# Performance work log

Measured on AMD Instinct MI355X. Metric: run time of the kernel, lower is better.

The kernel has to match this reference:

```python
import math
import jax, jax.numpy as jnp
from jax import lax
import numpy as np

D_MODEL = 1024
BATCH = 8
SEQ = 2048
DEPTH = 2

HEAD_DIM = 64
BLOCK = 128
WINDOW = 128
GRID_W = 64
A_HEADS = 6
A_KV_HEADS = 2
B_HEADS = 6
B_KV_HEADS = 2
C_HEADS = 6
C_V_DIM = 2 * HEAD_DIM
X_HEADS = 4
MEM_LEN = 256
REL_HEADS = 6
REL_BUCKETS = 32
REL_MAX_DIST = 128
ROPE_THETA = 10000.0
EPS = 1e-6
NEG_INF = -1e30
N_EVEN = (DEPTH + 1) // 2
N_ODD = DEPTH // 2

EVEN_MIX = (A_HEADS + B_HEADS + X_HEADS) * HEAD_DIM
ODD_MIX = C_HEADS * C_V_DIM + X_HEADS * HEAD_DIM
EVEN_SPLITS = (A_HEADS * HEAD_DIM, A_KV_HEADS * HEAD_DIM, A_KV_HEADS * HEAD_DIM,
               B_HEADS * HEAD_DIM, B_KV_HEADS * HEAD_DIM, B_KV_HEADS * HEAD_DIM,
               X_HEADS * HEAD_DIM, EVEN_MIX)
ODD_SPLITS = (C_HEADS * HEAD_DIM, C_HEADS * HEAD_DIM, C_HEADS * HEAD_DIM, C_HEADS * HEAD_DIM,
              C_HEADS * C_V_DIM, X_HEADS * HEAD_DIM, ODD_MIX)
EVEN_IN = sum(EVEN_SPLITS)
ODD_IN = sum(ODD_SPLITS)


def _split(t, sizes):
    idx = [int(s) for s in np.cumsum(sizes)[:-1]]
    return jnp.split(t, idx, axis=-1)


def rmsnorm(x, g):
    xf = x.astype(jnp.float32)
    y = xf * lax.rsqrt(jnp.mean(xf * xf, axis=-1, keepdims=True) + EPS)
    return (y * g.astype(jnp.float32)).astype(x.dtype)


def t5_bucket(rel):
    nb = REL_BUCKETS // 2
    max_exact = nb // 2
    ret = jnp.where(rel > 0, nb, 0)
    n = jnp.abs(rel)
    nf = jnp.maximum(n, 1).astype(jnp.float32)
    large = max_exact + (jnp.log(nf / max_exact) / math.log(REL_MAX_DIST / max_exact)
                         * (nb - max_exact)).astype(jnp.int32)
    large = jnp.minimum(large, nb - 1)
    return ret + jnp.where(n < max_exact, n, large)


def rel_bias_lookup(table, rel):
    return jnp.moveaxis(table[t5_bucket(rel)], -1, 0).astype(jnp.float32)


def windowed_gqa_sink(q, k, v, sink, table):
    Bn, S, H, D = q.shape
    KVH = k.shape[2]
    G = H // KVH
    nb = S // BLOCK
    pad = ((0, 0), (WINDOW, WINDOW), (0, 0), (0, 0))
    kp = jnp.pad(k, pad).reshape(Bn, nb + 2, BLOCK, KVH, D)
    vp = jnp.pad(v, pad).reshape(Bn, nb + 2, BLOCK, KVH, D)
    kw = jnp.concatenate([kp[:, :-2], kp[:, 1:-1], kp[:, 2:]], axis=2)
    vw = jnp.concatenate([vp[:, :-2], vp[:, 1:-1], vp[:, 2:]], axis=2)
    qb = q.reshape(Bn, nb, BLOCK, KVH, G, D)
    logits = jnp.einsum("bnqkgd,bnskd->bnkgqs", qb, kw).astype(jnp.float32) * (D ** -0.5)
    a = jnp.arange(BLOCK)[:, None]
    c = jnp.arange(3 * BLOCK)[None, :]
    rel = c - BLOCK - a
    bias = rel_bias_lookup(table, rel).reshape(KVH, G, BLOCK, 3 * BLOCK)
    kpos = jnp.arange(nb)[:, None] * BLOCK - BLOCK + c
    valid = ((jnp.abs(rel) <= WINDOW)[None]
             & (kpos >= 0)[:, None, :] & (kpos < S)[:, None, :])
    logits = jnp.where(valid[None, :, None, None], logits + bias, NEG_INF)
    sink_col = jnp.broadcast_to(sink.astype(jnp.float32).reshape(1, 1, KVH, G, 1, 1),
                                logits.shape[:-1] + (1,))
    p = jax.nn.softmax(jnp.concatenate([logits, sink_col], axis=-1), axis=-1)[..., :-1]
    out = jnp.einsum("bnkgqs,bnskd->bnqkgd", p.astype(v.dtype), vw)
    return out.reshape(Bn, S, H, D)


def axial_rope_tables(S):
    rows = S // GRID_W
    row = jnp.broadcast_to(jnp.arange(rows)[:, None], (rows, GRID_W)).reshape(-1)
    col = jnp.broadcast_to(jnp.arange(GRID_W)[None, :], (rows, GRID_W)).reshape(-1)
    half = HEAD_DIM // 2
    inv = 1.0 / (ROPE_THETA ** (jnp.arange(0, half, 2, dtype=jnp.float32) / half))
    ang = jnp.concatenate([row.astype(jnp.float32)[:, None] * inv,
                           col.astype(jnp.float32)[:, None] * inv], axis=-1)
    return jnp.cos(ang), jnp.sin(ang)


def apply_axial_rope(x, cos, sin):
    Bn, S, H, D = x.shape
    quarter = D // 4
    xr = x.astype(jnp.float32).reshape(Bn, S, H, 2, 2, quarter)
    x1, x2 = xr[..., 0, :], xr[..., 1, :]
    c = cos.reshape(S, 2, quarter)[None, :, None]
    s = sin.reshape(S, 2, quarter)[None, :, None]
    out = jnp.stack([x1 * c - x2 * s, x1 * s + x2 * c], axis=-2)
    return out.reshape(Bn, S, H, D).astype(x.dtype)


def dense_gqa_blocked(q, k, v):
    Bn, S, H, D = q.shape
    KVH = k.shape[2]
    G = H // KVH
    nb = S // BLOCK
    qb = q.reshape(Bn, nb, BLOCK, KVH, G, D).transpose(1, 0, 2, 3, 4, 5)

    def blk(qi):
        s = jnp.einsum("bqkgd,bskd->bkgqs", qi, k).astype(jnp.float32) * (D ** -0.5)
        p = jax.nn.softmax(s, axis=-1)
        return jnp.einsum("bkgqs,bskd->bqkgd", p.astype(v.dtype), v)

    out = lax.map(blk, qb)
    return out.transpose(1, 0, 2, 3, 4, 5).reshape(Bn, S, H, D)


def diff_attention_blocked(q1, q2, k1, k2, v, lam, table):
    Bn, S, H, D = q1.shape
    nb = S // BLOCK
    qb = jnp.stack([q1, q2], 0).reshape(2, Bn, nb, BLOCK, H, D).transpose(2, 0, 1, 3, 4, 5)
    kk = jnp.stack([k1, k2], 0)
    kpos = jnp.arange(S)

    def blk(args):
        n, qi = args
        s = jnp.einsum("ibqhd,ibshd->ibhqs", qi, kk).astype(jnp.float32) * (D ** -0.5)
        rel = kpos[None, :] - (n * BLOCK + jnp.arange(BLOCK))[:, None]
        p = jax.nn.softmax(s + rel_bias_lookup(table, rel)[None, None], axis=-1)
        w = p[0] - lam * p[1]
        return jnp.einsum("bhqs,bshe->bqhe", w.astype(v.dtype), v)

    out = lax.map(blk, (jnp.arange(nb), qb))
    return out.transpose(1, 0, 2, 3, 4).reshape(Bn, S, H, v.shape[-1])


def memory_cross_attention(q, mem_n, w_mem_kv):
    Bn, M, _ = mem_n.shape
    mk, mv = jnp.split(mem_n @ w_mem_kv, 2, axis=-1)
    mk = mk.reshape(Bn, M, X_HEADS, HEAD_DIM)
    mv = mv.reshape(Bn, M, X_HEADS, HEAD_DIM)
    s = jnp.einsum("bshd,bmhd->bhsm", q, mk).astype(jnp.float32) * (HEAD_DIM ** -0.5)
    p = jax.nn.softmax(s, axis=-1)
    return jnp.einsum("bhsm,bmhd->bshd", p.astype(mv.dtype), mv)


def even_layer(x, mem_n, table, norm_g, w_in, sink, q_norm, k_norm, w_mem_kv, w_out):
    Bn, S, _ = x.shape
    h = rmsnorm(x, norm_g)
    aq, ak, av, bq, bk, bv, xq, gate = _split(h @ w_in, EVEN_SPLITS)
    heads = lambda t, n: t.reshape(Bn, S, n, HEAD_DIM)
    y_a = windowed_gqa_sink(heads(aq, A_HEADS), heads(ak, A_KV_HEADS), heads(av, A_KV_HEADS),
                            sink, table)
    cos, sin = axial_rope_tables(S)
    qb = apply_axial_rope(rmsnorm(heads(bq, B_HEADS), q_norm), cos, sin)
    kb = apply_axial_rope(rmsnorm(heads(bk, B_KV_HEADS), k_norm), cos, sin)
    y_b = dense_gqa_blocked(qb, kb, heads(bv, B_KV_HEADS))
    y_x = memory_cross_attention(heads(xq, X_HEADS), mem_n, w_mem_kv)
    y = jnp.concatenate([y_a.reshape(Bn, S, -1), y_b.reshape(Bn, S, -1),
                         y_x.reshape(Bn, S, -1)], axis=-1) * jax.nn.silu(gate)
    return x + y @ w_out


def odd_layer(x, mem_n, table, norm_g, w_in, lq1, lk1, lq2, lk2, subln_g, w_mem_kv, w_out,
              lam_init):
    Bn, S, _ = x.shape
    h = rmsnorm(x, norm_g)
    q1, q2, k1, k2, v, xq, gate = _split(h @ w_in, ODD_SPLITS)
    heads = lambda t, n, d: t.reshape(Bn, S, n, d)
    lam = (jnp.exp(jnp.sum(lq1.astype(jnp.float32) * lk1.astype(jnp.float32)))
           - jnp.exp(jnp.sum(lq2.astype(jnp.float32) * lk2.astype(jnp.float32))) + lam_init)
    y_c = diff_attention_blocked(heads(q1, C_HEADS, HEAD_DIM), heads(q2, C_HEADS, HEAD_DIM),
                                 heads(k1, C_HEADS, HEAD_DIM), heads(k2, C_HEADS, HEAD_DIM),
                                 heads(v, C_HEADS, C_V_DIM), lam, table)
    y_c = rmsnorm(y_c, subln_g) * (1.0 - lam_init)
    y_x = memory_cross_attention(heads(xq, X_HEADS, HEAD_DIM), mem_n, w_mem_kv)
    y = jnp.concatenate([y_c.reshape(Bn, S, -1), y_x.reshape(Bn, S, -1)], axis=-1) \
        * jax.nn.silu(gate)
    return x + y @ w_out


def setup_inputs(seed: int = 0) -> dict:
    key = jax.random.key(seed)
    ks = jax.random.split(key, 21)
    f32 = jnp.float32
    nrm = lambda k, shape, s: jax.random.normal(k, shape, f32) * s
    gain = lambda k, shape: 1.0 + 0.02 * jax.random.normal(k, shape, f32)
    dinv = D_MODEL ** -0.5
    return {
        "x": nrm(ks[0], (BATCH, SEQ, D_MODEL), 1.0),
        "mem": nrm(ks[1], (BATCH, MEM_LEN, D_MODEL), 1.0),
        "rel_bias": nrm(ks[2], (REL_BUCKETS, REL_HEADS), 0.5),
        "mem_norm": gain(ks[3], (D_MODEL,)),
        "final_norm": gain(ks[4], (D_MODEL,)),
        "even_norm": gain(ks[5], (N_EVEN, D_MODEL)),
        "even_w_in": nrm(ks[6], (N_EVEN, D_MODEL, EVEN_IN), dinv),
        "even_sink": nrm(ks[7], (N_EVEN, A_HEADS), 1.0),
        "even_q_norm": gain(ks[8], (N_EVEN, HEAD_DIM)),
        "even_k_norm": gain(ks[9], (N_EVEN, HEAD_DIM)),
        "even_w_mem_kv": nrm(ks[10], (N_EVEN, D_MODEL, 2 * X_HEADS * HEAD_DIM), dinv),
        "even_w_out": nrm(ks[11], (N_EVEN, EVEN_MIX, D_MODEL), EVEN_MIX ** -0.5),
        "odd_norm": gain(ks[12], (N_ODD, D_MODEL)),
        "odd_w_in": nrm(ks[13], (N_ODD, D_MODEL, ODD_IN), dinv),
        "odd_lambda_q1": nrm(ks[14], (N_ODD, HEAD_DIM), 0.1),
        "odd_lambda_k1": nrm(ks[15], (N_ODD, HEAD_DIM), 0.1),
        "odd_lambda_q2": nrm(ks[16], (N_ODD, HEAD_DIM), 0.1),
        "odd_lambda_k2": nrm(ks[17], (N_ODD, HEAD_DIM), 0.1),
        "odd_subln": gain(ks[18], (N_ODD, C_V_DIM)),
        "odd_w_mem_kv": nrm(ks[19], (N_ODD, D_MODEL, 2 * X_HEADS * HEAD_DIM), dinv),
        "odd_w_out": nrm(ks[20], (N_ODD, ODD_MIX, D_MODEL), ODD_MIX ** -0.5),
    }


def reference(x, mem, rel_bias, mem_norm, final_norm, even_norm, even_w_in, even_sink,
              even_q_norm, even_k_norm, even_w_mem_kv, even_w_out, odd_norm, odd_w_in,
              odd_lambda_q1, odd_lambda_k1, odd_lambda_q2, odd_lambda_k2, odd_subln,
              odd_w_mem_kv, odd_w_out):
    mem_n = rmsnorm(mem, mem_norm)
    h = x
    for i in range(DEPTH):
        j = i // 2
        if i % 2 == 0:
            h = even_layer(h, mem_n, rel_bias, even_norm[j], even_w_in[j], even_sink[j],
                           even_q_norm[j], even_k_norm[j], even_w_mem_kv[j], even_w_out[j])
        else:
            lam_init = 0.8 - 0.6 * math.exp(-0.3 * i)
            h = odd_layer(h, mem_n, rel_bias, odd_norm[j], odd_w_in[j], odd_lambda_q1[j],
                          odd_lambda_k1[j], odd_lambda_q2[j], odd_lambda_k2[j], odd_subln[j],
                          odd_w_mem_kv[j], odd_w_out[j], lam_init)
    return rmsnorm(h, final_norm)
```

## Files before the change

kernel.hip:

```cpp
#include <hip/hip_runtime.h>
#include <cstdio>
#include <cstdint>
namespace pg8 {
#define PG8_LAS __attribute__((address_space(3)))
typedef unsigned short bf16_t;
typedef short bf16x8 __attribute__((ext_vector_type(8)));
typedef float f32x4 __attribute__((ext_vector_type(4)));
typedef unsigned u32x4 __attribute__((ext_vector_type(4)));
constexpr int BM = 256, BK = 64, HALF = 128, HTB = HALF * BK * 2  , STAGE_BYTES = 8 * HTB, NXCD = 8, WGM = 8;

__host__ __device__ __forceinline__ int lds_byte(int r, int c) { const int st = (r >> 4) * 2 + (c >> 5), rr = r & 15, cc = c & 31, ob = rr * 64 + cc * 2; return st * 1024 + (ob ^ (((ob >> 9) & 1) << 5)); }
__host__ __device__ __forceinline__ void stage_rc(int b, int& R, int& C) { const int st = b / 1024, sb = b % 1024, swz = sb ^ (((sb >> 9) & 1) << 5); R = (st >> 1) * 16 + swz / 64; C = (st & 1) * 32 + (swz % 64) / 2; }
__host__ __device__ __forceinline__ int perm32(int rho) { const int n = rho >> 4, i = rho & 15; return 8 * (i >> 2) + 4 * n + (i & 3); }

struct Unit { int pm, pn; };
struct Gemm { const bf16_t* A; const bf16_t* Bt; int M, N, K; };

struct StaticOrder {
    int nM, nN, nwg, G, c;
    __host__ __device__ void init(int M, int N, int G_, int c_) { nM = M / BM; nN = N / BM; nwg = nM * nN; G = G_; c = c_; }
    __host__ __device__ bool next(int i, Unit& u) const {
        const long L = (long)i * G + c; if (L >= nwg) return false;
        int wgid = (int)L; { const int q = nwg / NXCD, r = nwg % NXCD, xcd = wgid % NXCD, off = wgid / NXCD; wgid = (xcd < r ? xcd * (q + 1) : r * (q + 1) + (xcd - r) * q) + off; }
        const int nig = WGM * nN, gid = wgid / nig, fm = gid * WGM, gsz = (nM - fm) < WGM ? (nM - fm) : WGM;
// ... 47 lines not shown
struct ProjOrder {
    int nM, nN, nwg, ntot, G, c, pm_x, pn_x;
    __device__ void init(int M, int N, int G_, int c_, int extra, int pmx, int pnx) { nM = M / BM; nN = N / BM; nwg = nM * nN; ntot = nwg + extra; G = G_; c = c_; pm_x = pmx; pn_x = pnx; }
    __device__ bool next(int i, Unit& u) const {
        const long L = (long)i * G + c; if (L >= ntot) return false;
        if (L >= nwg) { const int k = (int)L - nwg; u.pm = pm_x + (k & 7); u.pn = pn_x + (k >> 3); return true; }
        int wgid = (int)L; { const int q = nwg / NXCD, r = nwg % NXCD, xcd = wgid % NXCD, off = wgid / NXCD; wgid = (xcd < r ? xcd * (q + 1) : r * (q + 1) + (xcd - r) * q) + off; }
        const int nig = WGM * nN, gid = wgid / nig, fm = gid * WGM, gsz = (nM - fm) < WGM ? (nM - fm) : WGM;
        u.pm = fm + ((wgid % nig) % gsz); u.pn = (wgid % nig) / gsz; return true;
    }
    __device__ __forceinline__ void a_ready(const Unit&) const {}
    __device__ __forceinline__ void done(const Unit&) const {}
};
template <class Epi, class Sched, bool ALIGN_EPI = false, bool SP2 = false>
__device__ __forceinline__ void gemm_phase(PG8_LAS unsigned char* lds, const Gemm g, const Sched& S, const Epi& E) {
    const int tid = threadIdx.x, wid = __builtin_amdgcn_readfirstlane(tid >> 6), lane = tid & 63, wr = wid >> 2, wc = wid & 3, fr = lane & 15, fq = lane >> 4;
    const int K = g.K, nt = K / BK;
    unsigned voffA[2], voffB[2];
#pragma unroll
    for (int i = 0; i < 2; ++i) { int R, C; stage_rc(tid * 16 + i * 8192, R, C); const int Rb = Epi::PERM ? ((R & ~31) + perm32(R & 31)) : R;
        voffA[i] = (unsigned)(R * K + C) * 2u; voffB[i] = (unsigned)(Rb * K + C) * 2u; }
    const size_t kstep = (size_t)(BK * 2);
    const size_t hstep = (size_t)HALF * K * 2;
    const size_t tstep = 2 * hstep;
    const unsigned ldsw = (unsigned)wid * 1024u;
    const int aoff = lds_byte(wr * 64 + fr, fq * 8), boff = lds_byte(wc * 32 + fr, fq * 8);
#define PG8_SA(b, h) (((b) * 2 + (h)) * HTB)
#define PG8_SB(b, h) ((4 + (b) * 2 + (h)) * HTB)
#define PG8_STAGE(bufoff, gbase, voff) do { _Pragma("unroll") for (int _i = 0; _i < 2; ++_i) \
        __builtin_amdgcn_global_load_lds((const unsigned*)((const char*)(gbase) + (voff)[_i]), (PG8_LAS unsigned*)(lds + (bufoff) + ldsw + _i * 8192), 16, 0, 0); } while (0)
#define PG8_LDA(dst, b, h) do { _Pragma("unroll") for (int m = 0; m < 4; ++m) _Pragma("unroll") for (int k = 0; k < 2; ++k) dst[m][k] = *(const PG8_LAS bf16x8*)(lds + PG8_SA(b, h) + aoff + m * 2048 + k * 1024); } while (0)
// ... 88 lines not shown
    if constexpr (Epi::AFTER_DRAIN) { E.fused(acc, cur, wr, wc, fr, fq, lds, wid, lane); S.done(cur); }
#undef PG8_SA
#undef PG8_SB
#undef PG8_STAGE
#undef PG8_LDA
#undef PG8_LDB
#undef PG8_MMA
#undef PG8_WAIT_V
#undef PG8_WAIT_L
#undef PG8_BAR
#undef PG8_SCHED
}
}

namespace att {
using bf16x8 = __attribute__((ext_vector_type(8))) short;
using s16x4 = __attribute__((ext_vector_type(4))) short;
using f32x16 = __attribute__((ext_vector_type(16))) float;
using u32x4 = __attribute__((ext_vector_type(4))) unsigned;
typedef unsigned short bf16_t;
#define ATT_LAS __attribute__((address_space(3)))
typedef ATT_LAS const char* lds_cptr;
typedef short v4i16_t __attribute__((ext_vector_type(4)));
constexpr float LOG2E = 1.4426950408889634f;
constexpr float C2 = 0.125f * LOG2E;
constexpr int LDS_WS = 98304, LDS_TAB = 100352, LDS_OST = 49152, LDS_END = 116736;
constexpr float THR = 8.0f;

__device__ __forceinline__ int crow(int r, int hi) { return (r & 3) + 8 * (r >> 2) + 4 * hi; }
__device__ __forceinline__ void glds16(const void* gsrc, unsigned lds_dst) { unsigned keep;
// ... 16 lines not shown
    const int b = n < 8 ? n : (n < 12 ? 8 : (n < 16 ? 9 : (n < 23 ? 10 : (n < 32 ? 11 : (n < 46 ? 12 : (n < 64 ? 13 : (n < 91 ? 14 : 15)))))));
    return b + (rel > 0 ? 16 : 0); }

struct UnitD {
    const bf16_t* Q; const bf16_t* Q2;
    const bf16_t* K; const bf16_t* K2; const bf16_t* V;
    bf16_t* O; const bf16_t* G;
    int qp, kp, op, gp;
    int t_lo, t_hi;
    int q0;
    int head; float sink2;
};

#define ATT_WAIT_BAR(N) asm volatile("s_waitcnt vmcnt(" #N ") lgkmcnt(0)\n\ts_barrier" ::: "memory")
#define ATT_MFMA(a, b, c) __builtin_amdgcn_mfma_f32_32x32x16_bf16(a, b, c, 0, 0, 0)

template <int MODE>
__device__ __forceinline__ void attn_unit(const UnitD& d, char* lds, const float* __restrict__ relb, const float* __restrict__ subg, float lam, float sub_scale) {
    constexpr int DV = (MODE == 3) ? 128 : 64, ND0 = DV / 32, SLOTB = (MODE == 3) ? 32768 : 16384, VOFF = (MODE == 3) ? 16384 : 8192;
    constexpr bool HASBIAS = (MODE == 0 || MODE == 3); constexpr int TOFF = (MODE == 3) ? 2048 : 512;
    int tid = threadIdx.x; asm volatile("" : "+v"(tid));
    const int lane = tid & 63, r32 = lane & 31, hi = lane >> 5; const int wid = __builtin_amdgcn_readfirstlane(tid >> 6);
    const int qblk = (MODE == 3) ? (wid & 3) : wid, stream = (MODE == 3) ? (wid >> 2) : 0;
    const unsigned lds0 = (unsigned)(uintptr_t)lds;
    const lds_cptr l3 = (lds_cptr)lds;
    ATT_LAS float* wsf = (ATT_LAS float*)(l3 + LDS_WS) + wid * 64;
    ATT_LAS float* tab = (ATT_LAS float*)(l3 + LDS_TAB);
    const bf16_t* ksrc = d.K + (long)lane * d.kp + wid * 8;
    const bf16_t* k2src = (MODE == 3) ? d.K2 + (long)lane * d.kp + wid * 8 : nullptr;
    const bf16_t* vsrc = d.V + (long)(16 * (wid & 3) + (lane >> 2)) * d.kp + (wid >> 2) * 32 + (lane & 3) * 8;
    const unsigned kdst = lds0 + wid * 1024, vdst = lds0 + VOFF + wid * 1024;
    const long tstep = (long)64 * d.kp;
#define ATT_DMA(t, slot) do { const unsigned so_ = (unsigned)(slot); \
        glds16(ksrc + (long)(t) * tstep, (unsigned)__builtin_amdgcn_readfirstlane(kdst + so_)); \
        if (MODE == 3) glds16(k2src + (long)(t) * tstep, (unsigned)__builtin_amdgcn_readfirstlane(kdst + 8192u + so_)); \
        glds16(vsrc + (long)(t) * tstep, (unsigned)__builtin_amdgcn_readfirstlane(vdst + so_)); \
        if (MODE == 3) glds16(vsrc + (long)(t) * tstep + 64, (unsigned)__builtin_amdgcn_readfirstlane(vdst + 8192u + so_)); } while (0)
    const int t_lo = d.t_lo, t_hi = d.t_hi;
    ATT_DMA(t_lo, 0);
    if (t_lo + 1 <= t_hi) ATT_DMA(t_lo + 1, SLOTB);
    const bf16_t* Qw = ((MODE == 3 && stream == 1) ? d.Q2 : d.Q) + (long)(qblk * 32 + r32) * d.qp + hi * 8;
    bf16x8 qr[4];
#pragma unroll
    for (int d0 = 0; d0 < 4; ++d0) qr[d0] = *reinterpret_cast<const bf16x8*>(Qw + d0 * 16);
    if (HASBIAS) {
        if (MODE == 3) { for (int i = tid; i < 4096; i += 512) { const int rel = i - 2048; tab[i] = relb[t5_bucket(rel) * 6 + d.head] * LOG2E; } }
        else { for (int i = tid; i < 1024; i += 512) { const int rel = i - 512; const int ar = rel < 0 ? -rel : rel; tab[i] = (ar <= 128) ? relb[t5_bucket(rel) * 6 + d.head] * LOG2E : -1e30f; } }
    }
    const int q0w = d.q0 + qblk * 32;
    int tw_lo = t_lo, tw_hi = t_hi;
    if (MODE == 0) { const int a = (q0w + 1024 - 128) / 64 - 16, b = (q0w + 159) / 64; tw_lo = a > t_lo ? a : t_lo; tw_hi = b < t_hi ? b : t_hi; }
    float mhat = 0.f, l_reg = 0.f; f32x16 o[ND0];
#pragma unroll
    for (int i = 0; i < ND0; ++i) o[i] = f32x16{};
    f32x16 negm = f32x16{};
    bool first = true;
    const lds_cptr kp0 = l3 + stream * 8192 + hi * 1024 + r32 * 16;
    const lds_cptr vp0 = l3 + VOFF + ((lane >> 4) & 1) * 32 + (lane & 3) * 8 + (4 * hi + ((lane & 15) >> 2)) * 64;
    int slot = 0;
    for (int t = t_lo; t <= t_hi; ++t) {
        if (t + 1 <= t_hi) { if (MODE == 3) ATT_WAIT_BAR(4); else ATT_WAIT_BAR(2); } else ATT_WAIT_BAR(0);
        if (t + 2 <= t_hi) { const int s2 = (slot >= SLOTB) ? slot - SLOTB : slot + 2 * SLOTB; ATT_DMA(t + 2, s2); }
        if (t >= tw_lo && t <= tw_hi) {
            f32x16 p0, p1;
// ... 36 lines not shown
            const u32x4 pw3 = {cvtpk(p1[8], p1[9]), cvtpk(p1[10], p1[11]), cvtpk(p1[12], p1[13]), cvtpk(p1[14], p1[15])};
            const lds_cptr vb = vp0 + slot;
#pragma unroll
            for (int d0 = 0; d0 < ND0; ++d0) {
                if (ND0 > 2) asm volatile("" ::: "memory");
#define ATT_VF(ks) ({ const s16x4 lo_ = vtr(vb + d0 * 4096 + (ks) * 1024), hi_ = vtr(vb + d0 * 4096 + (ks) * 1024 + 512); (bf16x8){lo_[0], lo_[1], lo_[2], lo_[3], hi_[0], hi_[1], hi_[2], hi_[3]}; })
                o[d0] = ATT_MFMA(__builtin_bit_cast(bf16x8, pw0), ATT_VF(0), o[d0]);
                o[d0] = ATT_MFMA(__builtin_bit_cast(bf16x8, pw1), ATT_VF(1), o[d0]);
                o[d0] = ATT_MFMA(__builtin_bit_cast(bf16x8, pw2), ATT_VF(2), o[d0]);
                o[d0] = ATT_MFMA(__builtin_bit_cast(bf16x8, pw3), ATT_VF(3), o[d0]);
#undef ATT_VF
            }
        }
        slot = (slot == 2 * SLOTB) ? 0 : slot + SLOTB;
    }
    int lane_e = lane; asm volatile("" : "+v"(lane_e));
    l_reg = halfsum(l_reg);
    if (MODE != 3) {
        if (hi == 0) wsf[32 + r32] = l_reg;
        asm volatile("s_waitcnt lgkmcnt(0)" ::: "memory");
        ATT_LAS bf16_t* stg = (ATT_LAS bf16_t*)(l3 + LDS_OST) + wid * 2048;
#pragma unroll
        for (int r = 0; r < 16; ++r) { const int orow = crow(r, hi); const float rl = __builtin_amdgcn_rcpf(wsf[32 + orow]);
#pragma unroll
            for (int d0 = 0; d0 < 2; ++d0) { const unsigned w = cvtpk(o[d0][r] * rl, 0.f); stg[orow * 64 + d0 * 32 + r32] = (bf16_t)(w & 0xffffu); } }
        asm volatile("s_waitcnt lgkmcnt(0)" ::: "memory");
        bf16_t* Ow = d.O + (long)(qblk * 32) * d.op; const bf16_t* Gw = d.G + (long)(qblk * 32) * d.gp;
#pragma unroll
        for (int i = 0; i < 4; ++i) { const int row = i * 8 + (lane_e >> 3), ch = lane_e & 7;
            const u32x4 v = *(const ATT_LAS u32x4*)(stg + row * 64 + ch * 8); const u32x4 g = *(const u32x4*)(Gw + (long)row * d.gp + ch * 8);
            u32x4 w; w.x = cvtpk(bflo(v.x) * bflo(g.x), bfhi(v.x) * bfhi(g.x)); w.y = cvtpk(bflo(v.y) * bflo(g.y), bfhi(v.y) * bfhi(g.y));
            w.z = cvtpk(bflo(v.z) * bflo(g.z), bfhi(v.z) * bfhi(g.z)); w.w = cvtpk(bflo(v.w) * bflo(g.w), bfhi(v.w) * bfhi(g.w));
            *(u32x4*)(Ow + (long)row * d.op + ch * 8) = w; }
        asm volatile("s_waitcnt vmcnt(0) lgkmcnt(0)\n\ts_barrier" ::: "memory");
    } else {
        asm volatile("s_waitcnt vmcnt(0) lgkmcnt(0)\n\ts_barrier" ::: "memory");
        ATT_LAS float* X = (ATT_LAS float*)l3 + qblk * 4096;
        if (hi == 0) wsf[32 + r32] = (stream == 0) ? __builtin_amdgcn_rcpf(l_reg) : lam * __builtin_amdgcn_rcpf(l_reg);
        asm volatile("s_waitcnt lgkmcnt(0)" ::: "memory");
#pragma unroll
        for (int r = 0; r < 16; ++r) { const float fr = wsf[32 + crow(r, hi)];
#pragma unroll
            for (int i = 0; i < ND0; ++i) o[i][r] *= fr; }
        if (stream == 1) {
#pragma unroll
            for (int i = 0; i < ND0; ++i)
#pragma unroll
                for (int r = 0; r < 16; ++r) X[(i * 16 + r) * 64 + lane] = o[i][r];
        }
        asm volatile("s_waitcnt lgkmcnt(0)\n\ts_barrier" ::: "memory");
        if (stream == 0) {
            float ss[16];
#pragma unroll
            for (int r = 0; r < 16; ++r) ss[r] = 0.f;
#pragma unroll
            for (int i = 0; i < ND0; ++i)
// ... 7 lines not shown
                ss[r] = __builtin_amdgcn_rsqf(ss[r] * (1.0f / 128.0f) + 1e-6f) * sub_scale; }
            ATT_LAS bf16_t* stg = (ATT_LAS bf16_t*)X;
#pragma unroll
            for (int i = 0; i < ND0; ++i) { const float gsub = subg[i * 32 + r32];
#pragma unroll
                for (int r = 0; r < 16; ++r) { const unsigned w = cvtpk(o[i][r] * ss[r] * gsub, 0.f); stg[crow(r, hi) * 128 + i * 32 + r32] = (bf16_t)(w & 0xffffu); } }
            asm volatile("s_waitcnt lgkmcnt(0)" ::: "memory");
            bf16_t* Ow = d.O + (long)(qblk * 32) * d.op; const bf16_t* Gw = d.G + (long)(qblk * 32) * d.gp;
#pragma unroll
            for (int i = 0; i < 8; ++i) { const int piece = i * 64 + lane_e, row = piece >> 4, ch = piece & 15;
                const u32x4 v = *(const ATT_LAS u32x4*)(stg + row * 128 + ch * 8); const u32x4 g = *(const u32x4*)(Gw + (long)row * d.gp + ch * 8);
                u32x4 w; w.x = cvtpk(bflo(v.x) * bflo(g.x), bfhi(v.x) * bfhi(g.x)); w.y = cvtpk(bflo(v.y) * bflo(g.y), bfhi(v.y) * bfhi(g.y));
                w.z = cvtpk(bflo(v.z) * bflo(g.z), bfhi(v.z) * bfhi(g.z)); w.w = cvtpk(bflo(v.w) * bflo(g.w), bfhi(v.w) * bfhi(g.w));
                *(u32x4*)(Ow + (long)row * d.op + ch * 8) = w; }
        }
        asm volatile("s_waitcnt vmcnt(0) lgkmcnt(0)\n\ts_barrier" ::: "memory");
    }
#undef ATT_DMA
}
}

constexpr int NWAVES = 8;
#ifndef MK_ONE_LAUNCH
#define MK_ONE_LAUNCH 1
#endif
constexpr int NPHASE = 10;

constexpr int BATCH = 8, SEQ = 2048, D = 1024, MEM = 256;
constexpr int M = BATCH * SEQ;
constexpr int MM = BATCH * MEM;
constexpr int N0 = 2560, N1 = 3584;
constexpr float EPS = 1e-6f;
constexpr float LAM_INIT = 0.35550906759096934f;
// ... 194 lines not shown
    const float* lq1 = args.in[14]; const float* lk1 = args.in[15]; const float* lq2 = args.in[16]; const float* lk2 = args.in[17]; const float* odd_subln = args.in[18];
    const float* odd_wmkv = args.in[19]; const float* odd_wout = args.in[20];
    float* out = args.out;
    bf16* W0t = (bf16*)(ws + WS_W0); bf16* Wmt = (bf16*)(ws + WS_WM); bf16* Wo0t = (bf16*)(ws + WS_WO0); bf16* W1t = (bf16*)(ws + WS_W1); bf16* Wo1t = (bf16*)(ws + WS_WO1);
    bf16* XN = (bf16*)(ws + WS_XN); bf16* MN = (bf16*)(ws + WS_MN); bf16* MKV = (bf16*)(ws + WS_MKV); bf16* Y = (bf16*)(ws + WS_Y); bf16* PR = (bf16*)(ws + WS_PR);

    for (int u = F.tid; u < (LDS_BYTES - LDSCTL_OFF) / 4; u += NWAVES * 64) ((LAS unsigned*)(F.lds + LDSCTL_OFF))[u] = 0u;
    __syncthreads();
    XcdBarrier bar; bar.bar = (unsigned*)(F.ctl + CW_BAR); bar.x = 0; bar.st = nullptr;
    const int lo = args.ph_lo, hi = args.ph_hi;
    if (hi - lo > 1) bar = xcd_barrier_post((unsigned*)(F.ctl + CW_BAR), F.MISC + 8);
#ifndef PH_MASK
#define PH_MASK 0x3ff
#endif
#define IN(k) (((PH_MASK >> (k)) & 1) && lo <= (k) && (k) < hi)
#define SEAM(k) do { if (IN(k) && IN((k) + 1)) xcd_barrier(bar); } while (0)
    const int gw = F.vcu * NWAVES + F.wave, NGW = F.G * NWAVES;

    if (IN(0)) {
        LAS float* scr = (LAS float*)(F.lds + RING_OFF + F.wave * 16384);
        constexpr int I_W0 = 16 * (N0 / 32), I_MK = 16 * (512 / 32), I_WO = 16 * (D / 32), I_W1 = 16 * (N1 / 32);
        constexpr int NITEMS = I_W0 + 2 * I_MK + 2 * I_WO + I_W1;
        for (int it = gw; it < NITEMS; it += NGW) {
            int r = it;
            if (r < I_W0) { p0_transpose_item(even_w_in, D, N0, W0t, 0, scr, r, F.lane); continue; } r -= I_W0;
            if (r < I_MK) { p0_transpose_item(even_wmkv, D, 512, Wmt, 0, scr, r, F.lane); continue; } r -= I_MK;
            if (r < I_MK) { p0_transpose_item(odd_wmkv, D, 512, Wmt, 512, scr, r, F.lane); continue; } r -= I_MK;
            if (r < I_WO) { p0_transpose_item(even_wout, D, D, Wo0t, 0, scr, r, F.lane); continue; } r -= I_WO;
            if (r < I_W1) { p0_transpose_item(odd_w_in, D, N1, W1t, 0, scr, r, F.lane); continue; } r -= I_W1;
            p0_transpose_item(odd_wout, D, D, Wo1t, 0, scr, r, F.lane);
        }
        for (int m = gw; m < M + MM; m += NGW) {
            if (m < M) rms_row_to_bf16(F.lane, x + (size_t)m * D, even_norm, XN + (size_t)m * D);
            else rms_row_to_bf16(F.lane, mem + (size_t)(m - M) * D, mem_norm, MN + (size_t)(m - M) * D);
        }
    }
    SEAM(0);
    if (IN(1)) {
        pg8::Gemm g{XN, W0t, M + MM, N0 + 1024, D}; pg8::ProjOrder S; S.init(M, N0, F.G, (int)blockIdx.x, 32, M / 256, N0 / 256);
        pg8::EpiProj E{PR, N0, 0x00000C07u, 0x000FF000u, att::C2, MKV, 1024, M / 256, N0 / 256};
        pg8::gemm_phase<pg8::EpiProj, pg8::ProjOrder, true, true>(F.lds + RING_OFF, g, S, E);
    }
    SEAM(1);
    if (IN(2)) {
        for (int m = gw; m < M; m += NGW) normrope_row(F.lane, PR + (size_t)m * N0, m & (SEQ - 1), even_qn, even_kn);
    }
    SEAM(2);
    if (IN(3)) {
        const int nslots = (F.G == 256) ? 6 : (1024 + F.G - 1) / F.G;
        for (int i = 0; i < nslots; ++i) {
            int kind = -1, b = 0, u = 0;
            if (F.G == 256) { b = F.vcu >> 5; const int j = F.vcu & 31;
                if (j < 16) { if (i < 2) { kind = 1; u = 2 * j + i; } }
                else { const int k = j - 16; if (i == 0) { kind = 1; u = 32 + k; } else if (i < 4) { kind = 0; u = 3 * k + (i - 1); } else { kind = 2; u = 2 * k + (i - 4); } } }
            else { const int L = i * F.G + (int)blockIdx.x; if (L < 384) { kind = 1; b = L / 48; u = L % 48; } else if (L < 768) { kind = 0; b = (L - 384) / 48; u = (L - 384) % 48; } else if (L < 1024) { kind = 2; b = (L - 768) / 32; u = (L - 768) % 32; } }
            if (kind < 0) continue;
            const int h = u >> 3, qb = u & 7, q0 = qb * 256; const size_t row0 = (size_t)b * SEQ;
            att::UnitD d; d.qp = N0; d.op = D; d.gp = N0; d.q0 = q0; d.Q2 = nullptr; d.K2 = nullptr; d.head = h; d.sink2 = 0.f;
            const bf16* prq = PR + (row0 + q0) * N0; const bf16* prk = PR + row0 * N0;
            if (kind == 0) { const int kvh = h / 3; d.Q = prq + L0_AQ + h * 64; d.K = prk + L0_AK + kvh * 64; d.V = prk + L0_AV + kvh * 64; d.kp = N0;
                d.O = Y + (row0 + q0) * D + h * 64; d.G = prq + L0_G + h * 64; d.sink2 = even_sink[h] * att::LOG2E;
                const int tl = q0 / 64 - 2, th = q0 / 64 + 5; d.t_lo = tl < 0 ? 0 : tl; d.t_hi = th > 31 ? 31 : th;
                att::attn_unit<0>(d, (char*)lds + RING_OFF, relb, nullptr, 0.f, 0.f); }
            else if (kind == 1) { const int kvh = h / 3; d.Q = prq + L0_BQ + h * 64; d.K = prk + L0_BK + kvh * 64; d.V = prk + L0_BV + kvh * 64; d.kp = N0;
                d.O = Y + (row0 + q0) * D + 384 + h * 64; d.G = prq + L0_G + 384 + h * 64; d.t_lo = 0; d.t_hi = 31;
                att::attn_unit<1>(d, (char*)lds + RING_OFF, relb, nullptr, 0.f, 0.f); }
            else { const bf16* mk = MKV + (size_t)b * MEM * 1024; d.Q = prq + L0_XQ + h * 64; d.K = mk + h * 64; d.V = mk + 256 + h * 64; d.kp = 1024;
                d.O = Y + (row0 + q0) * D + 768 + h * 64; d.G = prq + L0_G + 768 + h * 64; d.t_lo = 0; d.t_hi = 3;
                att::attn_unit<2>(d, (char*)lds + RING_OFF, relb, nullptr, 0.f, 0.f); }
        }
    }
    SEAM(3);
    if (IN(4)) {
        pg8::Gemm g{Y, Wo0t, M, D, D}; pg8::ProjOrder S; S.init(M, D, F.G, (int)blockIdx.x, 0, 0, 0);
        pg8::EpiRes E{x, out, D};
        pg8::gemm_phase<pg8::EpiRes, pg8::ProjOrder, false, true>(F.lds + RING_OFF, g, S, E);
    }
    SEAM(4);
    if (IN(5)) {
        for (int m = gw; m < M; m += NGW) rms_row_to_bf16(F.lane, out + (size_t)m * D, odd_norm, XN + (size_t)m * D);
    }
    SEAM(5);
    if (IN(6)) {
        pg8::Gemm g{XN, W1t, M, N1, D}; pg8::ProjOrder S; S.init(M, N1, F.G, (int)blockIdx.x, 0, 0, 0);
        pg8::EpiProj E{PR, N1, 0x000C003Fu, 0x0FF00000u, att::C2, nullptr, 0, 1 << 20, 0};
        pg8::gemm_phase<pg8::EpiProj, pg8::ProjOrder, true, true>(F.lds + RING_OFF, g, S, E);
    }
    SEAM(6);
    if (IN(7)) {
        float lam;
        { const float a = lq1[F.lane] * lk1[F.lane], c = lq2[F.lane] * lk2[F.lane]; lam = __expf(wave_sum(a)) - __expf(wave_sum(c)) + LAM_INIT; }
        const int nslots = (F.G == 256) ? 4 : (1024 + F.G - 1) / F.G;
        for (int i = 0; i < nslots; ++i) {
            int kind = -1, b = 0, h = 0, qb = 0;
            if (F.G == 256) { b = F.vcu >> 5; const int j = F.vcu & 31; if (i < 3) { kind = 3; h = 2 * i + (j >> 4); qb = j & 15; } else { kind = 2; h = j >> 3; qb = j & 7; } }
            else { const int L = i * F.G + (int)blockIdx.x; if (L < 768) { kind = 3; b = L / 96; h = (L % 96) / 16; qb = L % 16; } else if (L < 1024) { kind = 2; b = (L - 768) / 32; h = ((L - 768) % 32) / 8; qb = L % 8; } }
            if (kind < 0) continue;
            const size_t row0 = (size_t)b * SEQ;
            att::UnitD d; d.qp = N1; d.op = D; d.gp = N1; d.Q2 = nullptr; d.K2 = nullptr; d.head = h; d.sink2 = 0.f;
            if (kind == 3) { const int q0 = qb * 128; const bf16* prq = PR + (row0 + q0) * N1; const bf16* prk = PR + row0 * N1; d.q0 = q0;
                d.Q = prq + L1_Q1 + h * 64; d.Q2 = prq + L1_Q2 + h * 64; d.K = prk + L1_K1 + h * 64; d.K2 = prk + L1_K2 + h * 64; d.V = prk + L1_V + h * 128; d.kp = N1;
                d.O = Y + (row0 + q0) * D + h * 128; d.G = prq + L1_G + h * 128; d.t_lo = 0; d.t_hi = 31;
                att::attn_unit<3>(d, (char*)lds + RING_OFF, relb, odd_subln, lam, 1.0f - LAM_INIT); }
            else { const int q0 = qb * 256; const bf16* prq = PR + (row0 + q0) * N1; d.q0 = q0; const bf16* mk = MKV + (size_t)b * MEM * 1024;
                d.Q = prq + L1_XQ + h * 64; d.K = mk + 512 + h * 64; d.V = mk + 768 + h * 64; d.kp = 1024;
                d.O = Y + (row0 + q0) * D + 768 + h * 64; d.G = prq + L1_G + 768 + h * 64; d.t_lo = 0; d.t_hi = 3;
                att::attn_unit<2>(d, (char*)lds + RING_OFF, relb, nullptr, 0.f, 0.f); }
        }
// ... 40 lines not shown
```

Before: 823.3 us.

## Software-pipeline attention inner loop with split K/V DMA and MFMA row sums

Rewrites the attention inner loop, active by default through ATT_PIPE, as a two-stage software pipeline. QK^T for tile t+1 is interleaved with the exp and PV MFMAs of tile t. K and V loads are issued separately so K can be fetched two tiles ahead, and row sums are computed with an MFMA against a ones vector instead of cross-lane reductions. It also re-bases the far T5 bias into the initial accumulator, drops the vmcnt wait at unit end, and rebalances the layer-0 cross-attention slots across workgroups. Debug repetition and experiment macros are added but off by default. The risks are higher register pressure and more complex rescale and sync logic.

```diff
diff --git a/kernel.hip b/kernel.hip
--- a/kernel.hip
+++ b/kernel.hip
@@ -85,7 +85,8 @@
 };
 template <class Epi, class Sched, bool ALIGN_EPI = false, bool SP2 = false>
 __device__ __forceinline__ void gemm_phase(PG8_LAS unsigned char* lds, const Gemm g, const Sched& S, const Epi& E) {
-    const int tid = threadIdx.x, wid = __builtin_amdgcn_readfirstlane(tid >> 6), lane = tid & 63, wr = wid >> 2, wc = wid & 3, fr = lane & 15, fq = lane >> 4;
+    int tid = threadIdx.x; asm volatile("" : "+v"(tid));
+    const int wid = __builtin_amdgcn_readfirstlane(tid >> 6), lane = tid & 63, wr = wid >> 2, wc = wid & 3, fr = lane & 15, fq = lane >> 4;
     const int K = g.K, nt = K / BK;
     unsigned voffA[2], voffB[2];
 #pragma unroll
@@ -204,6 +205,9 @@
 }
 
 namespace att {
+#ifndef ATT_PIPE
+#define ATT_PIPE 1
+#endif
 using bf16x8 = __attribute__((ext_vector_type(8))) short;
 using s16x4 = __attribute__((ext_vector_type(4))) short;
 using f32x16 = __attribute__((ext_vector_type(16))) float;
@@ -250,6 +254,78 @@
 
 #define ATT_WAIT_BAR(N) asm volatile("s_waitcnt vmcnt(" #N ") lgkmcnt(0)\n\ts_barrier" ::: "memory")
 #define ATT_MFMA(a, b, c) __builtin_amdgcn_mfma_f32_32x32x16_bf16(a, b, c, 0, 0, 0)
+
+
+#define ATT_SBAR() __builtin_amdgcn_sched_barrier(0)
+#define ATT_PIN(x) asm volatile("" : "+v"(x))
+#define ATT_KLD(kb, i) (*(const ATT_LAS bf16x8*)((kb) + ((i) >> 1) * 2048 + ((i) & 1) * 512))
+template <int ND0> __device__ __forceinline__ bf16x8 att_vld(lds_cptr vb, int j) {
+    const int d0 = j % ND0, ks = j / ND0; const s16x4 lo_ = vtr(vb + d0 * 4096 + ks * 1024), hi_ = vtr(vb + d0 * 4096 + ks * 1024 + 512);
+    return (bf16x8){lo_[0], lo_[1], lo_[2], lo_[3], hi_[0], hi_[1], hi_[2], hi_[3]}; }
+__device__ __forceinline__ void att_qk_plain(f32x16& C0, f32x16& C1, const f32x16& negm, const bf16x8 (&qr)[4], lds_cptr kb) {
+#pragma unroll
+    for (int d0 = 0; d0 < 4; ++d0) { const bf16x8 b0 = ATT_KLD(kb, 2 * d0), b1 = ATT_KLD(kb, 2 * d0 + 1);
+        if (d0 == 0) { C0 = ATT_MFMA(b0, qr[0], negm); C1 = ATT_MFMA(b1, qr[0], negm); } else { C0 = ATT_MFMA(b0, qr[d0], C0); C1 = ATT_MFMA(b1, qr[d0], C1); } }
+}
+__device__ __forceinline__ void att_bias(f32x16& C0, f32x16& C1, const ATT_LAS float* tb) {
+#pragma unroll
+    for (int r = 0; r < 16; ++r) { C0[r] += tb[(r & 3) + 8 * (r >> 2)]; C1[r] += tb[32 + (r & 3) + 8 * (r >> 2)]; }
+}
+template <int ND0>
+__device__ __forceinline__ void att_step(f32x16& C0, f32x16& C1, f32x16& P0, f32x16& P1, f32x16 (&o)[ND0], f32x16& ol, const bf16x8& ones, f32x16& negm, const bf16x8 (&qr)[4], float& mhat, const float cfar, bool& resc,
+                                         ATT_LAS float* wsf, lds_cptr kb, lds_cptr vb, const bool near, const ATT_LAS float* tb, const int r32, const int hi) {
+    constexpr int NPV = 4 * ND0;
+    bf16x8 kf[8]; unsigned w[16]; bf16x8 vf[NPV];
+    ATT_SBAR();
+    kf[0] = ATT_KLD(kb, 0); kf[1] = ATT_KLD(kb, 1); kf[2] = ATT_KLD(kb, 2); kf[3] = ATT_KLD(kb, 3);
+    ATT_SBAR();
+#pragma unroll
+    for (int i = 0; i < 8; ++i) {
+        if (i + 4 < 8) kf[i + 4] = ATT_KLD(kb, i + 4);
+        if (i >= 4) vf[i - 4] = att_vld<ND0>(vb, i - 4);
+#if defined(EXP_QK2)
+        { f32x16 dummy_ = ATT_MFMA(kf[i], qr[i >> 1], negm); asm volatile("" :: "v"(dummy_)); }
+#endif
+        if (i == 0) C0 = ATT_MFMA(kf[0], qr[0], negm); else if (i == 1) C1 = ATT_MFMA(kf[1], qr[0], negm);
+        else if (i & 1) C1 = ATT_MFMA(kf[i], qr[i >> 1], C1); else C0 = ATT_MFMA(kf[i], qr[i >> 1], C0);
+#pragma unroll
+        for (int k = 0; k < 2; ++k) { const int pp = 2 * i + k, idx = 2 * pp; w[pp] = (idx < 16) ? cvtpk(P0[idx & 15], P0[(idx & 15) + 1]) : cvtpk(P1[idx & 15], P1[(idx & 15) + 1]); ATT_PIN(w[pp]); }
+        ATT_SBAR();
+    }
+    if (near) att_bias(C0, C1, tb);
+    { const float rm = rowmax(C0, C1); resc = false;
+      if (__builtin_expect(__any(rm > THR), 0)) { const float dl = __builtin_fmaxf(rm, 0.f); mhat += dl;
+#pragma unroll
+          for (int r = 0; r < 16; ++r) { C0[r] -= dl; C1[r] -= dl; negm[r] = cfar - mhat; }
+          asm volatile("" : "+v"(negm));
+          const float f = __builtin_amdgcn_exp2f(-dl); if (hi == 0) wsf[r32] = f; resc = true; } }
+    ATT_SBAR();
+    constexpr int NG = NPV + 4;
+#pragma unroll
+    for (int g = 0; g < NG; ++g) {
+        const int ks = g / (ND0 + 1), m = g % (ND0 + 1);
+        const u32x4 pwk = {w[4 * ks], w[4 * ks + 1], w[4 * ks + 2], w[4 * ks + 3]};
+        if (m < ND0) { const int j = ks * ND0 + m;
+            if (j + 4 < NPV) vf[j + 4] = att_vld<ND0>(vb, j + 4);
+            o[m] = ATT_MFMA(__builtin_bit_cast(bf16x8, pwk), vf[j], o[m]); }
+        else ol = ATT_MFMA(__builtin_bit_cast(bf16x8, pwk), ones, ol);
+        const int e0 = (32 * g) / NG, e1 = (32 * (g + 1)) / NG;
+#pragma unroll
+        for (int idx = e0; idx < e1; ++idx) { if (idx < 16) C0[idx & 15] = __builtin_amdgcn_exp2f(C0[idx & 15]); else C1[idx & 15] = __builtin_amdgcn_exp2f(C1[idx & 15]); }
+        if (e0 < 16) ATT_PIN(C0); if (e1 > 16) ATT_PIN(C1);
+        ATT_SBAR();
+    }
+}
+template <int ND0>
+__device__ __forceinline__ void att_drain(f32x16& P0, f32x16& P1, f32x16 (&o)[ND0], f32x16& ol, const bf16x8& ones, lds_cptr vb) {
+    u32x4 pw[4];
+#pragma unroll
+    for (int pp = 0; pp < 16; ++pp) { const int idx = 2 * pp; pw[pp >> 2][pp & 3] = (idx < 16) ? cvtpk(P0[idx & 15], P0[(idx & 15) + 1]) : cvtpk(P1[idx & 15], P1[(idx & 15) + 1]); }
+#pragma unroll
+    for (int j = 0; j < 4 * ND0; ++j) o[j % ND0] = ATT_MFMA(__builtin_bit_cast(bf16x8, pw[j / ND0]), att_vld<ND0>(vb, j), o[j % ND0]);
+#pragma unroll
+    for (int ks = 0; ks < 4; ++ks) ol = ATT_MFMA(__builtin_bit_cast(bf16x8, pw[ks]), ones, ol);
+}
 
 template <int MODE>
 __device__ __forceinline__ void attn_unit(const UnitD& d, char* lds, const float* __restrict__ relb, const float* __restrict__ subg, float lam, float sub_scale) {
@@ -267,23 +343,116 @@
     const bf16_t* vsrc = d.V + (long)(16 * (wid & 3) + (lane >> 2)) * d.kp + (wid >> 2) * 32 + (lane & 3) * 8;
     const unsigned kdst = lds0 + wid * 1024, vdst = lds0 + VOFF + wid * 1024;
     const long tstep = (long)64 * d.kp;
-#define ATT_DMA(t, slot) do { const unsigned so_ = (unsigned)(slot); \
+#define ATT_DMA_K(t, slot) do { const unsigned so_ = (unsigned)(slot); \
         glds16(ksrc + (long)(t) * tstep, (unsigned)__builtin_amdgcn_readfirstlane(kdst + so_)); \
-        if (MODE == 3) glds16(k2src + (long)(t) * tstep, (unsigned)__builtin_amdgcn_readfirstlane(kdst + 8192u + so_)); \
+        if (MODE == 3) glds16(k2src + (long)(t) * tstep, (unsigned)__builtin_amdgcn_readfirstlane(kdst + 8192u + so_)); } while (0)
+#define ATT_DMA_V(t, slot) do { const unsigned so_ = (unsigned)(slot); \
         glds16(vsrc + (long)(t) * tstep, (unsigned)__builtin_amdgcn_readfirstlane(vdst + so_)); \
         if (MODE == 3) glds16(vsrc + (long)(t) * tstep + 64, (unsigned)__builtin_amdgcn_readfirstlane(vdst + 8192u + so_)); } while (0)
+#define ATT_DMA(t, slot) do { ATT_DMA_K(t, slot); ATT_DMA_V(t, slot); } while (0)
+#if defined(EXP_DMA2)
+#define ATT_DMA_K2(t, slot) do { ATT_DMA_K(t, slot); ATT_DMA_K(t, slot); } while (0)
+#define ATT_DMA_V2(t, slot) do { ATT_DMA_V(t, slot); ATT_DMA_V(t, slot); } while (0)
+#else
+#define ATT_DMA_K2(t, slot) ATT_DMA_K(t, slot)
+#define ATT_DMA_V2(t, slot) ATT_DMA_V(t, slot)
+#endif
     const int t_lo = d.t_lo, t_hi = d.t_hi;
+#if ATT_PIPE
+    ATT_DMA_K(t_lo, 0); ATT_DMA_V(t_lo, 0); ATT_DMA_K(t_lo + 1, SLOTB);
+#else
     ATT_DMA(t_lo, 0);
     if (t_lo + 1 <= t_hi) ATT_DMA(t_lo + 1, SLOTB);
+#endif
     const bf16_t* Qw = ((MODE == 3 && stream == 1) ? d.Q2 : d.Q) + (long)(qblk * 32 + r32) * d.qp + hi * 8;
     bf16x8 qr[4];
 #pragma unroll
     for (int d0 = 0; d0 < 4; ++d0) qr[d0] = *reinterpret_cast<const bf16x8*>(Qw + d0 * 16);
     if (HASBIAS) {
-        if (MODE == 3) { for (int i = tid; i < 4096; i += 512) { const int rel = i - 2048; tab[i] = relb[t5_bucket(rel) * 6 + d.head] * LOG2E; } }
+        if (MODE == 3) { for (int i = tid; i < 4096; i += 512) { const int rel = i - 2048; tab[i] = (relb[t5_bucket(rel) * 6 + d.head] - (ATT_PIPE ? relb[15 * 6 + d.head] : 0.f)) * LOG2E; } }
         else { for (int i = tid; i < 1024; i += 512) { const int rel = i - 512; const int ar = rel < 0 ? -rel : rel; tab[i] = (ar <= 128) ? relb[t5_bucket(rel) * 6 + d.head] * LOG2E : -1e30f; } }
     }
     const int q0w = d.q0 + qblk * 32;
+#if ATT_PIPE
+    constexpr int NK = (MODE == 3) ? 2 : 1;
+    float mhat = 0.f; f32x16 o[ND0]; f32x16 ol = f32x16{};
+#pragma unroll
+    for (int i = 0; i < ND0; ++i) o[i] = f32x16{};
+    bf16x8 ones;
+#pragma unroll
+    for (int i = 0; i < 8; ++i) ones[i] = (short)0x3F80;
+    asm volatile("" : "+v"(ones));
+    float bneg2 = 0.f, bpos2 = 0.f;
+    if (MODE == 3) { bneg2 = relb[15 * 6 + d.head] * LOG2E; bpos2 = relb[31 * 6 + d.head] * LOG2E; }
+    float cfar = bneg2; bool is_right = false;
+    f32x16 negm;
+#pragma unroll
+    for (int r = 0; r < 16; ++r) negm[r] = cfar;
+    asm volatile("" : "+v"(negm));
+    bool resc = false;
+    const lds_cptr kp0 = l3 + stream * 8192 + hi * 1024 + r32 * 16;
+    const lds_cptr vp0 = l3 + VOFF + ((lane >> 4) & 1) * 32 + (lane & 3) * 8 + (4 * hi + ((lane & 15) >> 2)) * 64;
+    const ATT_LAS float* tb0 = tab + (-q0w - r32 + 4 * hi + TOFF);
+    f32x16 pA0, pA1, pB0, pB1;
+    int sl_prev = 0, sl_cur = 0, sl_next = SLOTB;
+#define ATT_ROT() do { sl_prev = sl_cur; sl_cur = sl_next; sl_next = (sl_next == 2 * SLOTB) ? 0 : sl_next + SLOTB; } while (0)
+#define ATT_RESC() do { if (resc) { asm volatile("s_waitcnt lgkmcnt(0)" ::: "memory"); _Pragma("unroll") for (int r = 0; r < 16; ++r) { const float fr_ = wsf[crow(r, hi)]; ol[r] *= fr_; _Pragma("unroll") for (int i_ = 0; i_ < ND0; ++i_) o[i_][r] *= fr_; } } } while (0)
+#define ATT_NEAR(t) (MODE == 0 || (MODE == 3 && (64 * (t) - q0w) >= -153 && (64 * (t) - q0w) <= 121))
+#define ATT_CFAR(t) do { if (MODE == 3) { const bool right_ = (64 * (t) - q0w >= 122); if (right_ != is_right) { asm volatile("; far-bias side flips" ::: "memory"); is_right = right_; cfar = right_ ? bpos2 : bneg2; \
+        _Pragma("unroll") for (int r = 0; r < 16; ++r) negm[r] = cfar - mhat; asm volatile("" : "+v"(negm)); } } } while (0)
+    if (MODE == 3) ATT_WAIT_BAR(4); else ATT_WAIT_BAR(2);
+    if (t_lo + 2 <= t_hi) ATT_DMA_K(t_lo + 2, 2 * SLOTB);
+    ATT_DMA_V(t_lo + 1, SLOTB);
+    ATT_CFAR(t_lo);
+    att_qk_plain(pA0, pA1, negm, qr, kp0);
+    if (HASBIAS) { if (ATT_NEAR(t_lo)) att_bias(pA0, pA1, tb0 + 64 * t_lo); }
+    { const float rm = rowmax(pA0, pA1); float dl = rm; if (MODE == 0) dl = __builtin_fmaxf(rm, d.sink2);
+      mhat = dl;
+#pragma unroll
+      for (int r = 0; r < 16; ++r) { pA0[r] = __builtin_amdgcn_exp2f(pA0[r] - dl); pA1[r] = __builtin_amdgcn_exp2f(pA1[r] - dl); negm[r] = cfar - mhat; }
+      asm volatile("" : "+v"(negm));
+      if (MODE == 0) { if (hi == 0) wsf[r32] = __builtin_amdgcn_exp2f(d.sink2 - mhat);
+          asm volatile("s_waitcnt lgkmcnt(0)" ::: "memory");
+#pragma unroll
+          for (int r = 0; r < 16; ++r) ol[r] = wsf[crow(r, hi)];
+          asm volatile("s_waitcnt lgkmcnt(0)" ::: "memory"); } }
+    ATT_ROT();
+    int t = t_lo + 1;
+#if defined(EXP_DMA2)
+#define ATT_STEP_WAIT(t) do { ATT_WAIT_BAR(0); \
+        if ((t) + 2 <= t_hi) ATT_DMA_K2((t) + 2, sl_prev); if ((t) + 1 <= t_hi) ATT_DMA_V2((t) + 1, sl_next); } while (0)
+#elif defined(EXP_WAIT0)
+#define ATT_STEP_WAIT(t) do { ATT_WAIT_BAR(0); \
+        if ((t) + 2 <= t_hi) ATT_DMA_K2((t) + 2, sl_prev); if ((t) + 1 <= t_hi) ATT_DMA_V2((t) + 1, sl_next); } while (0)
+#elif defined(EXP_BAR2)
+#define ATT_STEP_WAIT(t) do { if ((t) < t_hi) { if (MODE == 3) ATT_WAIT_BAR(4); else ATT_WAIT_BAR(2); } else { if (MODE == 3) ATT_WAIT_BAR(2); else ATT_WAIT_BAR(1); } asm volatile("s_barrier" ::: "memory"); \
+        if ((t) + 2 <= t_hi) ATT_DMA_K2((t) + 2, sl_prev); if ((t) + 1 <= t_hi) ATT_DMA_V2((t) + 1, sl_next); } while (0)
+#else
+#define ATT_STEP_WAIT(t) do { if ((t) < t_hi) { if (MODE == 3) ATT_WAIT_BAR(4); else ATT_WAIT_BAR(2); } else { if (MODE == 3) ATT_WAIT_BAR(2); else ATT_WAIT_BAR(1); } \
+        if ((t) + 2 <= t_hi) ATT_DMA_K2((t) + 2, sl_prev); if ((t) + 1 <= t_hi) ATT_DMA_V2((t) + 1, sl_next); } while (0)
+#endif
+    for (; t + 1 <= t_hi; t += 2) {
+        ATT_STEP_WAIT(t); ATT_CFAR(t);
+        att_step<ND0>(pB0, pB1, pA0, pA1, o, ol, ones, negm, qr, mhat, cfar, resc, wsf, kp0 + sl_cur, vp0 + sl_prev, HASBIAS && ATT_NEAR(t), tb0 + 64 * t, r32, hi);
+        ATT_RESC(); ATT_ROT();
+        ATT_STEP_WAIT(t + 1); ATT_CFAR(t + 1);
+        att_step<ND0>(pA0, pA1, pB0, pB1, o, ol, ones, negm, qr, mhat, cfar, resc, wsf, kp0 + sl_cur, vp0 + sl_prev, HASBIAS && ATT_NEAR(t + 1), tb0 + 64 * (t + 1), r32, hi);
+        ATT_RESC(); ATT_ROT();
+    }
+    if (t <= t_hi) {
+        ATT_STEP_WAIT(t); ATT_CFAR(t);
+        att_step<ND0>(pB0, pB1, pA0, pA1, o, ol, ones, negm, qr, mhat, cfar, resc, wsf, kp0 + sl_cur, vp0 + sl_prev, HASBIAS && ATT_NEAR(t), tb0 + 64 * t, r32, hi);
+        ATT_RESC(); ATT_ROT();
+        pA0 = pB0; pA1 = pB1;
+    }
+    ATT_WAIT_BAR(0);
+    att_drain<ND0>(pA0, pA1, o, ol, ones, vp0 + sl_prev);
+#undef ATT_STEP_WAIT
+#undef ATT_ROT
+#undef ATT_RESC
+#undef ATT_NEAR
+#undef ATT_CFAR
+#else
     int tw_lo = t_lo, tw_hi = t_hi;
     if (MODE == 0) { const int a = (q0w + 1024 - 128) / 64 - 16, b = (q0w + 159) / 64; tw_lo = a > t_lo ? a : t_lo; tw_hi = b < t_hi ? b : t_hi; }
     float mhat = 0.f, l_reg = 0.f; f32x16 o[ND0];
@@ -350,14 +519,24 @@
         }
         slot = (slot == 2 * SLOTB) ? 0 : slot + SLOTB;
     }
+#endif
     int lane_e = lane; asm volatile("" : "+v"(lane_e));
+#if !ATT_PIPE
     l_reg = halfsum(l_reg);
+#endif
     if (MODE != 3) {
+#if !ATT_PIPE
         if (hi == 0) wsf[32 + r32] = l_reg;
         asm volatile("s_waitcnt lgkmcnt(0)" ::: "memory");
+#endif
         ATT_LAS bf16_t* stg = (ATT_LAS bf16_t*)(l3 + LDS_OST) + wid * 2048;
 #pragma unroll
-        for (int r = 0; r < 16; ++r) { const int orow = crow(r, hi); const float rl = __builtin_amdgcn_rcpf(wsf[32 + orow]);
+        for (int r = 0; r < 16; ++r) { const int orow = crow(r, hi);
+#if ATT_PIPE
+            const float rl = __builtin_amdgcn_rcpf(ol[r]);
+#else
+            const float rl = __builtin_amdgcn_rcpf(wsf[32 + orow]);
+#endif
 #pragma unroll
             for (int d0 = 0; d0 < 2; ++d0) { const unsigned w = cvtpk(o[d0][r] * rl, 0.f); stg[orow * 64 + d0 * 32 + r32] = (bf16_t)(w & 0xffffu); } }
         asm volatile("s_waitcnt lgkmcnt(0)" ::: "memory");
@@ -368,14 +547,21 @@
             u32x4 w; w.x = cvtpk(bflo(v.x) * bflo(g.x), bfhi(v.x) * bfhi(g.x)); w.y = cvtpk(bflo(v.y) * bflo(g.y), bfhi(v.y) * bfhi(g.y));
             w.z = cvtpk(bflo(v.z) * bflo(g.z), bfhi(v.z) * bfhi(g.z)); w.w = cvtpk(bflo(v.w) * bflo(g.w), bfhi(v.w) * bfhi(g.w));
             *(u32x4*)(Ow + (long)row * d.op + ch * 8) = w; }
-        asm volatile("s_waitcnt vmcnt(0) lgkmcnt(0)\n\ts_barrier" ::: "memory");
+        asm volatile("s_waitcnt lgkmcnt(0)\n\ts_barrier" ::: "memory");
     } else {
         asm volatile("s_waitcnt vmcnt(0) lgkmcnt(0)\n\ts_barrier" ::: "memory");
         ATT_LAS float* X = (ATT_LAS float*)l3 + qblk * 4096;
+#if !ATT_PIPE
         if (hi == 0) wsf[32 + r32] = (stream == 0) ? __builtin_amdgcn_rcpf(l_reg) : lam * __builtin_amdgcn_rcpf(l_reg);
         asm volatile("s_waitcnt lgkmcnt(0)" ::: "memory");
-#pragma unroll
-        for (int r = 0; r < 16; ++r) { const float fr = wsf[32 + crow(r, hi)];
+#endif
+#pragma unroll
+        for (int r = 0; r < 16; ++r) {
+#if ATT_PIPE
+            const float fr = (stream == 0) ? __builtin_amdgcn_rcpf(ol[r]) : lam * __builtin_amdgcn_rcpf(ol[r]);
+#else
+            const float fr = wsf[32 + crow(r, hi)];
+#endif
 #pragma unroll
             for (int i = 0; i < ND0; ++i) o[i][r] *= fr; }
         if (stream == 1) {
@@ -413,9 +599,11 @@
                 w.z = cvtpk(bflo(v.z) * bflo(g.z), bfhi(v.z) * bfhi(g.z)); w.w = cvtpk(bflo(v.w) * bflo(g.w), bfhi(v.w) * bfhi(g.w));
                 *(u32x4*)(Ow + (long)row * d.op + ch * 8) = w; }
         }
-        asm volatile("s_waitcnt vmcnt(0) lgkmcnt(0)\n\ts_barrier" ::: "memory");
+        asm volatile("s_waitcnt lgkmcnt(0)\n\ts_barrier" ::: "memory");
     }
 #undef ATT_DMA
+#undef ATT_DMA_K
+#undef ATT_DMA_V
 }
 }
 
@@ -640,6 +828,10 @@
 #define PH_MASK 0x3ff
 #endif
 #define IN(k) (((PH_MASK >> (k)) & 1) && lo <= (k) && (k) < hi)
+#ifndef REP_MASK
+#define REP_MASK 0
+#endif
+#define NREP(k) (1 + ((REP_MASK >> (k)) & 1))
 #define SEAM(k) do { if (IN(k) && IN((k) + 1)) xcd_barrier(bar); } while (0)
     const int gw = F.vcu * NWAVES + F.wave, NGW = F.G * NWAVES;
 
@@ -662,7 +854,7 @@
         }
     }
     SEAM(0);
-    if (IN(1)) {
+    for (int rep_ = 0; rep_ < NREP(1); ++rep_) if (IN(1)) {
         pg8::Gemm g{XN, W0t, M + MM, N0 + 1024, D}; pg8::ProjOrder S; S.init(M, N0, F.G, (int)blockIdx.x, 32, M / 256, N0 / 256);
         pg8::EpiProj E{PR, N0, 0x00000C07u, 0x000FF000u, att::C2, MKV, 1024, M / 256, N0 / 256};
         pg8::gemm_phase<pg8::EpiProj, pg8::ProjOrder, true, true>(F.lds + RING_OFF, g, S, E);
@@ -674,11 +866,11 @@
     SEAM(2);
     if (IN(3)) {
         const int nslots = (F.G == 256) ? 6 : (1024 + F.G - 1) / F.G;
-        for (int i = 0; i < nslots; ++i) {
+        for (int ii = 0; ii < nslots * NREP(3); ++ii) { const int i = ii >= nslots ? ii - nslots : ii;
             int kind = -1, b = 0, u = 0;
             if (F.G == 256) { b = F.vcu >> 5; const int j = F.vcu & 31;
-                if (j < 16) { if (i < 2) { kind = 1; u = 2 * j + i; } }
-                else { const int k = j - 16; if (i == 0) { kind = 1; u = 32 + k; } else if (i < 4) { kind = 0; u = 3 * k + (i - 1); } else { kind = 2; u = 2 * k + (i - 4); } } }
+                if (j < 16) { if (i < 2) { kind = 1; u = 2 * j + i; } else if (i == 2) { kind = 2; u = j; } }
+                else { const int k = j - 16; if (i == 0) { kind = 1; u = 32 + k; } else if (i < 4) { kind = 0; u = 3 * k + (i - 1); } else if (i == 4) { kind = 2; u = 16 + k; } } }
             else { const int L = i * F.G + (int)blockIdx.x; if (L < 384) { kind = 1; b = L / 48; u = L % 48; } else if (L < 768) { kind = 0; b = (L - 384) / 48; u = (L - 384) % 48; } else if (L < 1024) { kind = 2; b = (L - 768) / 32; u = (L - 768) % 32; } }
             if (kind < 0) continue;
             const int h = u >> 3, qb = u & 7, q0 = qb * 256; const size_t row0 = (size_t)b * SEQ;
@@ -697,7 +889,7 @@
         }
     }
     SEAM(3);
-    if (IN(4)) {
+    for (int rep_ = 0; rep_ < NREP(4); ++rep_) if (IN(4)) {
         pg8::Gemm g{Y, Wo0t, M, D, D}; pg8::ProjOrder S; S.init(M, D, F.G, (int)blockIdx.x, 0, 0, 0);
         pg8::EpiRes E{x, out, D};
         pg8::gemm_phase<pg8::EpiRes, pg8::ProjOrder, false, true>(F.lds + RING_OFF, g, S, E);
@@ -707,7 +899,7 @@
         for (int m = gw; m < M; m += NGW) rms_row_to_bf16(F.lane, out + (size_t)m * D, odd_norm, XN + (size_t)m * D);
     }
     SEAM(5);
-    if (IN(6)) {
+    for (int rep_ = 0; rep_ < NREP(6); ++rep_) if (IN(6)) {
         pg8::Gemm g{XN, W1t, M, N1, D}; pg8::ProjOrder S; S.init(M, N1, F.G, (int)blockIdx.x, 0, 0, 0);
         pg8::EpiProj E{PR, N1, 0x000C003Fu, 0x0FF00000u, att::C2, nullptr, 0, 1 << 20, 0};
         pg8::gemm_phase<pg8::EpiProj, pg8::ProjOrder, true, true>(F.lds + RING_OFF, g, S, E);
@@ -717,7 +909,7 @@
         float lam;
         { const float a = lq1[F.lane] * lk1[F.lane], c = lq2[F.lane] * lk2[F.lane]; lam = __expf(wave_sum(a)) - __expf(wave_sum(c)) + LAM_INIT; }
         const int nslots = (F.G == 256) ? 4 : (1024 + F.G - 1) / F.G;
-        for (int i = 0; i < nslots; ++i) {
+        for (int ii = 0; ii < nslots * NREP(7); ++ii) { const int i = ii >= nslots ? ii - nslots : ii;
             int kind = -1, b = 0, h = 0, qb = 0;
             if (F.G == 256) { b = F.vcu >> 5; const int j = F.vcu & 31; if (i < 3) { kind = 3; h = 2 * i + (j >> 4); qb = j & 15; } else { kind = 2; h = j >> 3; qb = j & 7; } }
             else { const int L = i * F.G + (int)blockIdx.x; if (L < 768) { kind = 3; b = L / 96; h = (L % 96) / 16; qb = L % 16; } else if (L < 1024) { kind = 2; b = (L - 768) / 32; h = ((L - 768) % 32) / 8; qb = L % 8; } }
```

Result: faster. 760.3 us (-7.7%).
